# Kernel optimization log

Hardware: AMD Instinct MI355X
Metric: run time of the kernel (lower is better)

The kernel has to match this reference:

```python
"""Hybrid streaming encoder trunk, one inference step for two request groups sharing weights.

Each of DEPTH layers (parallel head groups, Hymba-style):
  h = RMSNorm(x)
  z = h @ w_in                      # one combined projection, columns split [conv GLU value | conv GLU gate | pool input]
  conv group (Conformer conv module): GLU -> causal depthwise conv (width 31) -> LayerNorm over channels -> swish
  pool group (multi-scale PoolFormer): 4 channel groups, trailing means over 2/4/8/16 frames minus the frame,
                                       per-group linear map, per-channel scale
  x += concat(conv_out, pool_out) @ w_out   # one output projection (also the conv module's last pointwise map)
  x += relu(RMSNorm(x) @ w_ff1)^2 @ w_ff2   # squared-ReLU MLP
  x += sigmoid(RMSNorm(x) @ w_gate) * (p[i] @ w_ple)   # per-layer input embedding
final RMSNorm.

Inputs:
  x_prompt (BATCH, SEQ, D_MODEL), x_sample (DEC_BATCH, DEC_SEQ, D_MODEL)
  p_prompt (DEPTH, BATCH, SEQ, PLE_DIM), p_sample (DEPTH, DEC_BATCH, DEC_SEQ, PLE_DIM)
  cache_conv (DEPTH, DEC_BATCH, CONV_WIDTH-1, D_CONV): last 30 GLU-output rows per layer
  cache_pool (DEPTH, DEC_BATCH, MAX_POOL-1, D_POOL): last 15 pool-input rows per layer
Returns the tuple
  (y_prompt (BATCH, SEQ, D_MODEL),
   y_sample (DEC_BATCH, DEC_SEQ, D_MODEL),
   new_conv_prompt (DEPTH, BATCH, CONV_WIDTH-1, D_CONV),
   new_pool_prompt (DEPTH, BATCH, MAX_POOL-1, D_POOL),
   new_conv_sample (DEPTH, DEC_BATCH, CONV_WIDTH-1, D_CONV),
   new_pool_sample (DEPTH, DEC_BATCH, MAX_POOL-1, D_POOL))
"""
import jax, jax.numpy as jnp
from jax import lax

D_MODEL = 1024
BATCH = 8
SEQ = 4096
DEPTH = 4
DEC_BATCH = 8
DEC_SEQ = 64
PAST_LEN = 2048

D_MIX = D_MODEL
D_CONV = D_MIX // 2
D_POOL = D_MIX - D_CONV
CONV_WIDTH = 31
POOL_WINDOWS = (2, 4, 8, 16)
N_POOL_GROUPS = len(POOL_WINDOWS)
POOL_GROUP = D_POOL // N_POOL_GROUPS
MAX_POOL = max(POOL_WINDOWS)
D_FF = 4 * D_MODEL
PLE_DIM = 256
EPS = 1e-6


def _rmsnorm(x, g):
    xf = x.astype(jnp.float32)
    r = xf * lax.rsqrt(jnp.mean(xf * xf, axis=-1, keepdims=True) + EPS)
    return (r * g.astype(jnp.float32)).astype(x.dtype)


def _layernorm(x, g, b):
    xf = x.astype(jnp.float32)
    mu = jnp.mean(xf, axis=-1, keepdims=True)
    var = jnp.mean(jnp.square(xf - mu), axis=-1, keepdims=True)
    y = (xf - mu) * lax.rsqrt(var + EPS) * g.astype(jnp.float32) + b.astype(jnp.float32)
    return y.astype(x.dtype)


def _layer(x, p, conv_buf, pool_buf, pos0, w_in, conv_w, conv_b, ln_g, ln_b, pool_w, pool_scale,
           w_out, g_mix, g_ffn, g_ple, w_ff1, w_ff2, w_ple, w_gate):
    B, L, _ = x.shape
    h = _rmsnorm(x, g_mix)
    z = h @ w_in
    a = z[..., :D_CONV]
    gt = z[..., D_CONV:2 * D_CONV]
    u = z[..., 2 * D_CONV:]

    c = a * jax.nn.sigmoid(gt)
    c_pad = jnp.concatenate([conv_buf.astype(c.dtype), c], axis=1)
    cv = lax.conv_general_dilated(
        c_pad, conv_w[:, None, :].astype(c.dtype), (1,), 'VALID',
        dimension_numbers=('NWC', 'WIO', 'NWC'), feature_group_count=D_CONV)
    cv = cv + conv_b
    cv = _layernorm(cv, ln_g, ln_b)
    cv = cv * jax.nn.sigmoid(cv)
    new_conv = c_pad[:, -(CONV_WIDTH - 1):]

    u_pad = jnp.concatenate([pool_buf.astype(u.dtype), u], axis=1)
    new_pool = u_pad[:, -(MAX_POOL - 1):]
    uf = u_pad.astype(jnp.float32)
    csum = jnp.concatenate([jnp.zeros((B, 1, D_POOL), jnp.float32), jnp.cumsum(uf, axis=1)], axis=1)
    csum = csum.reshape(B, L + MAX_POOL, N_POOL_GROUPS, POOL_GROUP)
    pos = pos0 + jnp.arange(L)
    means = []
    for g, w in enumerate(POOL_WINDOWS):
        s = csum[:, MAX_POOL:, g] - csum[:, MAX_POOL - w:MAX_POOL - w + L, g]
        cnt = jnp.minimum(w, pos + 1).astype(jnp.float32)
        means.append(s / cnt[None, :, None])
    pooled = jnp.stack(means, axis=2)
    d = pooled - uf[:, MAX_POOL - 1:].reshape(B, L, N_POOL_GROUPS, POOL_GROUP)
    pm = jnp.einsum('blgc,gcd->blgd', d.astype(x.dtype), pool_w).reshape(B, L, D_POOL) * pool_scale

    x = x + jnp.concatenate([cv.astype(x.dtype), pm.astype(x.dtype)], axis=-1) @ w_out

    h2 = _rmsnorm(x, g_ffn)
    x = x + jnp.square(jax.nn.relu(h2 @ w_ff1)) @ w_ff2

    gate = jax.nn.sigmoid(_rmsnorm(x, g_ple) @ w_gate)
    x = x + gate * (p @ w_ple)
    return x, new_conv, new_pool


def _trunk(x, p, conv_bufs, pool_bufs, pos0, w_in, conv_w, conv_b, ln_g, ln_b, pool_w, pool_scale,
           w_out, g_mix, g_ffn, g_ple, w_ff1, w_ff2, w_ple, w_gate, g_final):
    new_convs, new_pools = [], []
    for i in range(DEPTH):
        x, nc, npl = _layer(x, p[i], conv_bufs[i], pool_bufs[i], pos0, w_in[i], conv_w[i], conv_b[i],
                            ln_g[i], ln_b[i], pool_w[i], pool_scale[i], w_out[i], g_mix[i], g_ffn[i],
                            g_ple[i], w_ff1[i], w_ff2[i], w_ple[i], w_gate[i])
        new_convs.append(nc)
        new_pools.append(npl)
    return _rmsnorm(x, g_final), jnp.stack(new_convs, 0), jnp.stack(new_pools, 0)


def setup_inputs(seed: int = 0) -> dict:
    key = jax.random.key(seed)
    ks = jax.random.split(key, 24)
    f32 = jnp.float32
    nrm = lambda k, s, sc: (jax.random.normal(k, s, f32) * sc).astype(f32)
    return {
        "x_prompt": nrm(ks[0], (BATCH, SEQ, D_MODEL), 1.0),
        "x_sample": nrm(ks[1], (DEC_BATCH, DEC_SEQ, D_MODEL), 1.0),
        "p_prompt": nrm(ks[2], (DEPTH, BATCH, SEQ, PLE_DIM), 1.0),
        "p_sample": nrm(ks[3], (DEPTH, DEC_BATCH, DEC_SEQ, PLE_DIM), 1.0),
        "cache_conv": nrm(ks[4], (DEPTH, DEC_BATCH, CONV_WIDTH - 1, D_CONV), 1.0),
        "cache_pool": nrm(ks[5], (DEPTH, DEC_BATCH, MAX_POOL - 1, D_POOL), 1.0),
        "w_in": nrm(ks[6], (DEPTH, D_MODEL, 2 * D_CONV + D_POOL), D_MODEL ** -0.5),
        "conv_w": nrm(ks[7], (DEPTH, CONV_WIDTH, D_CONV), CONV_WIDTH ** -0.5),
        "conv_b": nrm(ks[8], (DEPTH, D_CONV), 0.02),
        "ln_g": 1.0 + nrm(ks[9], (DEPTH, D_CONV), 0.05),
        "ln_b": nrm(ks[10], (DEPTH, D_CONV), 0.02),
        "pool_w": nrm(ks[11], (DEPTH, N_POOL_GROUPS, POOL_GROUP, POOL_GROUP), POOL_GROUP ** -0.5),
        "pool_scale": 1.0 + nrm(ks[12], (DEPTH, D_POOL), 0.05),
        "w_out": nrm(ks[13], (DEPTH, D_MIX, D_MODEL), D_MIX ** -0.5),
        "g_mix": 1.0 + nrm(ks[14], (DEPTH, D_MODEL), 0.05),
        "g_ffn": 1.0 + nrm(ks[15], (DEPTH, D_MODEL), 0.05),
        "g_ple": 1.0 + nrm(ks[16], (DEPTH, D_MODEL), 0.05),
        "w_ff1": nrm(ks[17], (DEPTH, D_MODEL, D_FF), D_MODEL ** -0.5),
        "w_ff2": nrm(ks[18], (DEPTH, D_FF, D_MODEL), D_FF ** -0.5),
        "w_ple": nrm(ks[19], (DEPTH, PLE_DIM, D_MODEL), PLE_DIM ** -0.5),
        "w_gate": nrm(ks[20], (DEPTH, D_MODEL, D_MODEL), D_MODEL ** -0.5),
        "g_final": 1.0 + nrm(ks[21], (D_MODEL,), 0.05),
    }


def reference(x_prompt, x_sample, p_prompt, p_sample, cache_conv, cache_pool, w_in, conv_w, conv_b,
              ln_g, ln_b, pool_w, pool_scale, w_out, g_mix, g_ffn, g_ple, w_ff1, w_ff2, w_ple, w_gate,
              g_final):
    B = x_prompt.shape[0]
    zero_conv = jnp.zeros((DEPTH, B, CONV_WIDTH - 1, D_CONV), x_prompt.dtype)
    zero_pool = jnp.zeros((DEPTH, B, MAX_POOL - 1, D_POOL), x_prompt.dtype)
    y_prompt, new_conv_prompt, new_pool_prompt = _trunk(
        x_prompt, p_prompt, zero_conv, zero_pool, 0, w_in, conv_w, conv_b, ln_g, ln_b, pool_w,
        pool_scale, w_out, g_mix, g_ffn, g_ple, w_ff1, w_ff2, w_ple, w_gate, g_final)
    y_sample, new_conv_sample, new_pool_sample = _trunk(
        x_sample, p_sample, cache_conv, cache_pool, PAST_LEN, w_in, conv_w, conv_b, ln_g, ln_b, pool_w,
        pool_scale, w_out, g_mix, g_ffn, g_ple, w_ff1, w_ff2, w_ple, w_gate, g_final)
    return (y_prompt, y_sample, new_conv_prompt, new_pool_prompt, new_conv_sample, new_pool_sample)
```

## Files before the change

kernel.hip:

```cpp
#include <hip/hip_runtime.h>
#include <hip/hip_cooperative_groups.h>
#include <cstdio>
#include <cstdint>
namespace cg = cooperative_groups;
namespace pg8 {
#define PG8_LAS __attribute__((address_space(3)))
typedef unsigned short bf16_t;
typedef short bf16x8 __attribute__((ext_vector_type(8)));
typedef float f32x4 __attribute__((ext_vector_type(4)));
typedef unsigned u32x4 __attribute__((ext_vector_type(4)));
constexpr int BM = 256, BK = 64, HALF = 128, HTB = HALF * BK * 2  , STAGE_BYTES = 8 * HTB, NXCD = 8, WGM = 8;

__host__ __device__ __forceinline__ int lds_byte(int r, int c) { const int st = (r >> 4) * 2 + (c >> 5), rr = r & 15, cc = c & 31, ob = rr * 64 + cc * 2; return st * 1024 + (ob ^ (((ob >> 9) & 1) << 5)); }
__host__ __device__ __forceinline__ void stage_rc(int b, int& R, int& C) { const int st = b / 1024, sb = b % 1024, swz = sb ^ (((sb >> 9) & 1) << 5); R = (st >> 1) * 16 + swz / 64; C = (st & 1) * 32 + (swz % 64) / 2; }
__host__ __device__ __forceinline__ int perm32(int rho) { const int n = rho >> 4, i = rho & 15; return 8 * (i >> 2) + 4 * n + (i & 3); }

struct Unit { int pm, pn; };
struct Gemm { const bf16_t* A; const bf16_t* Bt; int M, N, K; };

struct StaticOrder {
    int nM, nN, nwg, G, c;
    __host__ __device__ void init(int M, int N, int G_, int c_) { nM = M / BM; nN = N / BM; nwg = nM * nN; G = G_; c = c_; }
    __host__ __device__ bool next(int i, Unit& u) const {
        const long L = (long)i * G + c; if (L >= nwg) return false;
        int wgid = (int)L; { const int q = nwg / NXCD, r = nwg % NXCD, xcd = wgid % NXCD, off = wgid / NXCD; wgid = (xcd < r ? xcd * (q + 1) : r * (q + 1) + (xcd - r) * q) + off; }
        const int nig = WGM * nN, gid = wgid / nig, fm = gid * WGM, gsz = (nM - fm) < WGM ? (nM - fm) : WGM;
        u.pm = fm + ((wgid % nig) % gsz); u.pn = (wgid % nig) / gsz; return true;
    }
    __device__ __forceinline__ void a_ready(const Unit&) const {}
    __device__ __forceinline__ void done(const Unit&) const {}
};
constexpr int E_MP = 32768;
__device__ __forceinline__ unsigned cvt_pk_bf16(float lo, float hi) { unsigned r; asm volatile("v_cvt_pk_bf16_f32 %0, %1, %2" : "=v"(r) : "v"(lo), "v"(hi)); return r; }
__device__ __forceinline__ float sigm(float x) { return __builtin_amdgcn_rcpf(1.0f + __expf(-x)); }
__device__ __forceinline__ u32x4 pack8(const f32x4 v0, const f32x4 v1) { u32x4 w; w.x = cvt_pk_bf16(v0[0], v0[1]); w.y = cvt_pk_bf16(v0[2], v0[3]); w.z = cvt_pk_bf16(v1[0], v1[1]); w.w = cvt_pk_bf16(v1[2], v1[3]); return w; }
typedef unsigned long long ssq_t;
__device__ __forceinline__ float rs_of(const ssq_t* ssq, int r) { return rsqrtf((float)ssq[r] * (1.0f / (1024.0f * 1048576.0f)) + 1e-6f); }
__device__ __forceinline__ float rs_from(ssq_t v) { return rsqrtf((float)v * (1.0f / (1024.0f * 1048576.0f)) + 1e-6f); }
__device__ __forceinline__ void ssq_add(ssq_t* p, float ss) { atomicAdd(p, (ssq_t)(ss * 1048576.0f)); }

struct EpiGLU {
    static constexpr bool PERM = true, AFTER_DRAIN = false;
    bf16_t* C; bf16_t* U; const ssq_t* ssq;
    __device__ __forceinline__ void operator()(const f32x4 (&acc)[2][2][4][2], const Unit& u, int wr, int wc, int fr0, int fq0) const {
        int fr = fr0, fq = fq0; asm volatile("" : "+v"(fr), "+v"(fq));
        const int row0 = u.pm * BM + wr * 64 + fr;
        if (u.pn < 4) {
            const int ch0 = u.pn * 128 + wc * 32 + 8 * fq;
#pragma unroll
            for (int ai = 0; ai < 2; ++ai)
#pragma unroll
                for (int m = 0; m < 4; ++m) { const int r = row0 + ai * HALF + m * 16; const float rsv = rs_of(ssq, r);
                    f32x4 c0, c1;
#pragma unroll
                    for (int j = 0; j < 4; ++j) { c0[j] = (acc[ai][0][m][0][j] * rsv) * sigm(acc[ai][1][m][0][j] * rsv); c1[j] = (acc[ai][0][m][1][j] * rsv) * sigm(acc[ai][1][m][1][j] * rsv); }
                    *(u32x4*)(C + (size_t)r * 512 + ch0) = pack8(c0, c1); }
        } else {
            const int uc0 = (u.pn - 4) * 256 + wc * 32 + 8 * fq;
#pragma unroll
            for (int ai = 0; ai < 2; ++ai)
#pragma unroll
                for (int m = 0; m < 4; ++m) { const int r = row0 + ai * HALF + m * 16; const float rsv = rs_of(ssq, r);
#pragma unroll
                    for (int bj = 0; bj < 2; ++bj) *(u32x4*)(U + (size_t)r * 512 + uc0 + bj * HALF) = pack8(acc[ai][bj][m][0] * rsv, acc[ai][bj][m][1] * rsv); }
        }
    }
};
__device__ __forceinline__ void unpack8(const u32x4 w, f32x4& a, f32x4& b) {
    a[0] = __uint_as_float(w.x << 16); a[1] = __uint_as_float(w.x & 0xffff0000u); a[2] = __uint_as_float(w.y << 16); a[3] = __uint_as_float(w.y & 0xffff0000u);
    b[0] = __uint_as_float(w.z << 16); b[1] = __uint_as_float(w.z & 0xffff0000u); b[2] = __uint_as_float(w.w << 16); b[3] = __uint_as_float(w.w & 0xffff0000u); }
__device__ __forceinline__ float sumsq8(const f32x4 a, const f32x4 b) { return (a[0] * a[0] + a[1] * a[1]) + (a[2] * a[2] + a[3] * a[3]) + (b[0] * b[0] + b[1] * b[1]) + (b[2] * b[2] + b[3] * b[3]); }
__device__ __forceinline__ void ssq_add8(ssq_t* ssq_out, const float (&ss)[8], int row0, int fr, int fq) {
#pragma unroll
    for (int e = 0; e < 2; ++e) { const float v = fq == 0 ? ss[e] : (fq == 1 ? ss[2 + e] : (fq == 2 ? ss[4 + e] : ss[6 + e])); const int idx = 2 * fq + e;
        ssq_add(ssq_out + row0 + (idx >> 2) * HALF + (idx & 3) * 16, v); }
}
struct EpiRes {
    static constexpr bool PERM = true, AFTER_DRAIN = false;
    const bf16_t* base; bf16_t* XB; ssq_t* ssq_out;
    __device__ __forceinline__ void operator()(const f32x4 (&acc)[2][2][4][2], const Unit& u, int wr, int wc, int fr0, int fq0) const {
        int fr = fr0, fq = fq0; asm volatile("" : "+v"(fr), "+v"(fq));
        const int row0 = u.pm * BM + wr * 64 + fr, col0 = u.pn * BM + wc * 32 + 8 * fq;
        float ssv[8];
        u32x4 bw[2][4][2];
#pragma unroll
        for (int m = 0; m < 4; ++m)
#pragma unroll
            for (int bj = 0; bj < 2; ++bj) bw[0][m][bj] = *(const u32x4*)(base + (size_t)(row0 + m * 16) * 1024 + col0 + bj * HALF);
#pragma unroll
        for (int m = 0; m < 2; ++m)
#pragma unroll
            for (int bj = 0; bj < 2; ++bj) bw[1][m][bj] = *(const u32x4*)(base + (size_t)(row0 + HALF + m * 16) * 1024 + col0 + bj * HALF);
        __builtin_amdgcn_sched_barrier(0);
#pragma unroll
        for (int ai = 0; ai < 2; ++ai) {
#pragma unroll
            for (int m = 0; m < 4; ++m) { const int r = row0 + ai * HALF + m * 16; float ss = 0.f;
#pragma unroll
                for (int bj = 0; bj < 2; ++bj) { const size_t off = (size_t)r * 1024 + col0 + bj * HALF;
                    f32x4 b0, b1; unpack8(bw[ai][m][bj], b0, b1);
                    const u32x4 w = pack8(b0 + acc[ai][bj][m][0], b1 + acc[ai][bj][m][1]); *(u32x4*)(XB + off) = w;
                    unpack8(w, b0, b1); ss += sumsq8(b0, b1); }
                ss += __shfl_xor(ss, 16); ss += __shfl_xor(ss, 32);
                ssv[ai * 4 + m] = ss;
                if (ai == 0 && m == 1) {
                    __builtin_amdgcn_sched_barrier(0);
#pragma unroll
                    for (int m2 = 2; m2 < 4; ++m2)
#pragma unroll
                        for (int bj = 0; bj < 2; ++bj) bw[1][m2][bj] = *(const u32x4*)(base + (size_t)(row0 + HALF + m2 * 16) * 1024 + col0 + bj * HALF);
                    __builtin_amdgcn_sched_barrier(0); } }
        }
        ssq_add8(ssq_out, ssv, u.pm * BM + wr * 64 + fr, fr, fq);
        __builtin_amdgcn_sched_barrier(0);
    }
};
struct EpiRelu2 {
    static constexpr bool PERM = true, AFTER_DRAIN = false;
    bf16_t* H; const ssq_t* ssq;
    __device__ __forceinline__ void operator()(const f32x4 (&acc)[2][2][4][2], const Unit& u, int wr, int wc, int fr0, int fq0) const {
        int fr = fr0, fq = fq0; asm volatile("" : "+v"(fr), "+v"(fq));
        const int row0 = u.pm * BM + wr * 64 + fr, col0 = u.pn * BM + wc * 32 + 8 * fq;
#pragma unroll
        for (int ai = 0; ai < 2; ++ai)
#pragma unroll
            for (int m = 0; m < 4; ++m) { const int r = row0 + ai * HALF + m * 16; const float rsv = rs_of(ssq, r);
#pragma unroll
                for (int bj = 0; bj < 2; ++bj) { f32x4 v0 = acc[ai][bj][m][0] * rsv, v1 = acc[ai][bj][m][1] * rsv;
#pragma unroll
                    for (int j = 0; j < 4; ++j) { v0[j] = fmaxf(v0[j], 0.f); v1[j] = fmaxf(v1[j], 0.f); }
                    *(u32x4*)(H + (size_t)r * 4096 + col0 + bj * HALF) = pack8(v0 * v0, v1 * v1); } }
    }
};
struct EpiQ {
    static constexpr bool PERM = true, AFTER_DRAIN = false;
    bf16_t* Q;
    __device__ __forceinline__ void operator()(const f32x4 (&acc)[2][2][4][2], const Unit& u, int wr, int wc, int fr0, int fq0) const {
        int fr = fr0, fq = fq0; asm volatile("" : "+v"(fr), "+v"(fq));
        const int row0 = u.pm * BM + wr * 64 + fr, col0 = u.pn * BM + wc * 32 + 8 * fq;
#pragma unroll
        for (int ai = 0; ai < 2; ++ai)
#pragma unroll
            for (int m = 0; m < 4; ++m) { const int r = row0 + ai * HALF + m * 16;
#pragma unroll
                for (int bj = 0; bj < 2; ++bj) *(u32x4*)(Q + (size_t)r * 1024 + col0 + bj * HALF) = pack8(acc[ai][bj][m][0], acc[ai][bj][m][1]); }
    }
};
struct EpiGate {
    static constexpr bool PERM = true, AFTER_DRAIN = false;
    const bf16_t* Q; const bf16_t* XBin; bf16_t* XBout; const ssq_t* ssq; ssq_t* ssq_out;
    __device__ __forceinline__ void operator()(const f32x4 (&acc)[2][2][4][2], const Unit& u, int wr, int wc, int fr0, int fq0) const {
        int fr = fr0, fq = fq0; asm volatile("" : "+v"(fr), "+v"(fq));
        const int row0 = u.pm * BM + wr * 64 + fr, col0 = u.pn * BM + wc * 32 + 8 * fq;
        float ssv[8];
#pragma unroll
        for (int ai = 0; ai < 2; ++ai) {
            u32x4 qw[4][2], xw[4][2]; ssq_t sq[4];
#pragma unroll
            for (int m = 0; m < 4; ++m) { sq[m] = ssq[row0 + ai * HALF + m * 16];
#pragma unroll
                for (int bj = 0; bj < 2; ++bj) { const size_t off = (size_t)(row0 + ai * HALF + m * 16) * 1024 + col0 + bj * HALF; qw[m][bj] = *(const u32x4*)(Q + off); xw[m][bj] = *(const u32x4*)(XBin + off); } }
            __builtin_amdgcn_sched_barrier(0);
#pragma unroll
            for (int m = 0; m < 4; ++m) { const int r = row0 + ai * HALF + m * 16; const float rsv = rsqrtf((float)sq[m] * (1.0f / (1024.0f * 1048576.0f)) + 1e-6f); float ss = 0.f;
#pragma unroll
                for (int bj = 0; bj < 2; ++bj) { const size_t off = (size_t)r * 1024 + col0 + bj * HALF;
                    f32x4 q0, q1, x0, x1; unpack8(qw[m][bj], q0, q1); unpack8(xw[m][bj], x0, x1);
                    f32x4 o0, o1;
#pragma unroll
                    for (int j = 0; j < 4; ++j) { o0[j] = x0[j] + sigm(acc[ai][bj][m][0][j] * rsv) * q0[j]; o1[j] = x1[j] + sigm(acc[ai][bj][m][1][j] * rsv) * q1[j]; }
                    const u32x4 w = pack8(o0, o1); *(u32x4*)(XBout + off) = w;
                    unpack8(w, o0, o1); ss += sumsq8(o0, o1); }
                ss += __shfl_xor(ss, 16); ss += __shfl_xor(ss, 32);
                ssv[ai * 4 + m] = ss; }
            __builtin_amdgcn_sched_barrier(0);
        }
        ssq_add8(ssq_out, ssv, row0, fr, fq);
    }
};
template <class Epi, class Sched, bool ALIGN_EPI = false, bool SP2 = false>
__device__ __forceinline__ void gemm_phase(PG8_LAS unsigned char* lds, const Gemm g, const Sched& S, const Epi& E) {
    int tid_ = threadIdx.x; asm volatile("" : "+v"(tid_));
    const int tid = tid_, wid = __builtin_amdgcn_readfirstlane(tid >> 6), lane = tid & 63, wr = wid >> 2, wc = wid & 3, fr = lane & 15, fq = lane >> 4;
    int K_ = g.K; asm volatile("" : "+s"(K_));
    const int K = K_, nt = K / BK;
    unsigned voffA[2], voffB[2];
#pragma unroll
    for (int i = 0; i < 2; ++i) { int R, C; stage_rc(tid * 16 + i * 8192, R, C); const int Rb = Epi::PERM ? ((R & ~31) + perm32(R & 31)) : R;
        voffA[i] = (unsigned)(R * K + C) * 2u; voffB[i] = (unsigned)(Rb * K + C) * 2u; }
    const size_t kstep = (size_t)(BK * 2);
    const size_t hstep = (size_t)HALF * K * 2;
    const size_t tstep = 2 * hstep;
    const unsigned ldsw = (unsigned)wid * 1024u;
    const int aoff = lds_byte(wr * 64 + fr, fq * 8), boff = lds_byte(wc * 32 + fr, fq * 8);
#define PG8_SA(b, h) (((b) * 2 + (h)) * HTB)
#define PG8_SB(b, h) ((4 + (b) * 2 + (h)) * HTB)
#define PG8_STAGE(bufoff, gbase, voff) do { _Pragma("unroll") for (int _i = 0; _i < 2; ++_i) \
        __builtin_amdgcn_global_load_lds((const unsigned*)((const char*)(gbase) + (voff)[_i]), (PG8_LAS unsigned*)(lds + (bufoff) + ldsw + _i * 8192), 16, 0, 0); } while (0)
#define PG8_LDA(dst, b, h) do { _Pragma("unroll") for (int m = 0; m < 4; ++m) _Pragma("unroll") for (int k = 0; k < 2; ++k) dst[m][k] = *(const PG8_LAS bf16x8*)(lds + PG8_SA(b, h) + aoff + m * 2048 + k * 1024); } while (0)
#define PG8_LDB(dst, b, h) do { _Pragma("unroll") for (int n = 0; n < 2; ++n) _Pragma("unroll") for (int k = 0; k < 2; ++k) dst[n][k] = *(const PG8_LAS bf16x8*)(lds + PG8_SB(b, h) + boff + n * 2048 + k * 1024); } while (0)
#define PG8_MMA(ai, bj, At, Bt) do { __builtin_amdgcn_s_setprio(1); _Pragma("unroll") for (int m = 0; m < 4; ++m) _Pragma("unroll") for (int n = 0; n < 2; ++n) _Pragma("unroll") for (int k = 0; k < 2; ++k) \
        acc[ai][bj][m][n] = __builtin_amdgcn_mfma_f32_16x16x32_bf16(Bt[n][k], At[m][k], acc[ai][bj][m][n], 0, 0, 0); __builtin_amdgcn_s_setprio(0); } while (0)
#define PG8_WAIT_V(n) asm volatile("s_waitcnt vmcnt(" #n ")" ::: "memory")
#define PG8_WAIT_L(n) asm volatile("s_waitcnt lgkmcnt(" #n ")" ::: "memory")
#define PG8_BAR __builtin_amdgcn_s_barrier()
#define PG8_SCHED __builtin_amdgcn_sched_barrier(0)
    Unit cur, nxt; int ui = 0;
    if (!S.next(0, cur)) return;
    f32x4 acc[2][2][4][2];
#pragma unroll
    for (int a = 0; a < 2; ++a)
#pragma unroll
        for (int b = 0; b < 2; ++b)
#pragma unroll
            for (int m = 0; m < 4; ++m)
#pragma unroll
                for (int n = 0; n < 2; ++n) acc[a][b][m][n] = (f32x4){0.f, 0.f, 0.f, 0.f};
    bf16x8 At[4][2], B0[2][2], B1[2][2];
    const char* cA = (const char*)g.A + (size_t)cur.pm * tstep; const char* cB = (const char*)g.Bt + (size_t)cur.pn * tstep;
    S.a_ready(cur);
    if constexpr (SP2) {
        PG8_STAGE(PG8_SB(0, 0), cB, voffB); PG8_STAGE(PG8_SB(0, 1), cB + hstep, voffB); PG8_STAGE(PG8_SA(0, 0), cA, voffA); PG8_STAGE(PG8_SA(0, 1), cA + hstep, voffA);
        if (wr == 1) PG8_BAR;
        PG8_WAIT_V(2); PG8_BAR;
        PG8_STAGE(PG8_SB(1, 0), cB + kstep, voffB); PG8_STAGE(PG8_SA(1, 0), cA + kstep, voffA); PG8_STAGE(PG8_SB(1, 1), cB + hstep + kstep, voffB);
        PG8_WAIT_V(6); PG8_BAR;
    } else {
        PG8_STAGE(PG8_SB(0, 0), cB, voffB); PG8_STAGE(PG8_SA(0, 0), cA, voffA); PG8_STAGE(PG8_SB(0, 1), cB + hstep, voffB); PG8_STAGE(PG8_SA(0, 1), cA + hstep, voffA);
        if (wr == 1) PG8_BAR;
        PG8_WAIT_V(4); PG8_BAR;
        PG8_STAGE(PG8_SB(1, 0), cB + kstep, voffB); PG8_STAGE(PG8_SA(1, 0), cA + kstep, voffA); PG8_STAGE(PG8_SB(1, 1), cB + hstep + kstep, voffB);
        PG8_WAIT_V(6); PG8_BAR;
    }
    for (;;) {
        const bool has_next = S.next(ui + 1, nxt);
        const char* nA = has_next ? (const char*)g.A + (size_t)nxt.pm * tstep : cA; const char* nB = has_next ? (const char*)g.Bt + (size_t)nxt.pn * tstep : cB;
        for (int t = 0; t < nt; t += 2) {
            const bool last = (t == nt - 2);
            const char* a1 = cA + (size_t)(t + 1) * kstep;
            const char* a2 = last ? nA : cA + (size_t)(t + 2) * kstep; const char* b2 = last ? nB : cB + (size_t)(t + 2) * kstep;
            const char* a3 = a2 + kstep; const char* b3 = b2 + kstep;
            if (last && has_next) S.a_ready(nxt);
            if constexpr (SP2) {
            PG8_LDB(B0, 0, 0); PG8_LDB(B1, 0, 1); PG8_SCHED; PG8_LDA(At, 0, 0); PG8_STAGE(PG8_SA(1, 1), a1 + hstep, voffA);
            PG8_WAIT_V(8); PG8_WAIT_L(0); PG8_BAR; PG8_MMA(0, 0, At, B0); PG8_MMA(0, 1, At, B1); PG8_BAR; PG8_SCHED;
            PG8_LDA(At, 0, 1); PG8_STAGE(PG8_SB(0, 0), b2, voffB); PG8_STAGE(PG8_SB(0, 1), b2 + hstep, voffB); PG8_STAGE(PG8_SA(0, 0), a2, voffA);
            PG8_WAIT_V(8); PG8_WAIT_L(0); PG8_BAR; PG8_MMA(1, 0, At, B0); PG8_MMA(1, 1, At, B1); PG8_BAR; PG8_SCHED;
            PG8_LDB(B0, 1, 0); PG8_LDB(B1, 1, 1); PG8_SCHED; PG8_LDA(At, 1, 0); PG8_STAGE(PG8_SA(0, 1), a2 + hstep, voffA);
            PG8_WAIT_V(8); PG8_WAIT_L(0); PG8_BAR; PG8_MMA(0, 0, At, B0); PG8_MMA(0, 1, At, B1); PG8_BAR; PG8_SCHED;
            PG8_LDA(At, 1, 1); PG8_STAGE(PG8_SB(1, 0), b3, voffB); PG8_STAGE(PG8_SB(1, 1), b3 + hstep, voffB); PG8_STAGE(PG8_SA(1, 0), a3, voffA);
            PG8_WAIT_V(8); PG8_WAIT_L(0); PG8_BAR; PG8_MMA(1, 0, At, B0); PG8_MMA(1, 1, At, B1); PG8_BAR; PG8_SCHED;
            } else {
            PG8_LDB(B0, 0, 0); PG8_SCHED; PG8_LDA(At, 0, 0); PG8_STAGE(PG8_SA(1, 1), a1 + hstep, voffA);
            PG8_WAIT_L(8); PG8_BAR; PG8_WAIT_L(0); PG8_MMA(0, 0, At, B0); PG8_BAR; PG8_SCHED;
            PG8_LDB(B1, 0, 1); PG8_STAGE(PG8_SB(0, 0), b2, voffB);
            PG8_BAR; PG8_WAIT_L(0); PG8_MMA(0, 1, At, B1); PG8_BAR;
            PG8_LDA(At, 0, 1); PG8_STAGE(PG8_SA(0, 0), a2, voffA);
            PG8_BAR; PG8_WAIT_L(0); PG8_MMA(1, 0, At, B0); PG8_BAR; PG8_SCHED;
            PG8_STAGE(PG8_SB(0, 1), b2 + hstep, voffB);
            PG8_WAIT_V(6); PG8_BAR; PG8_MMA(1, 1, At, B1); PG8_BAR;
            PG8_LDB(B0, 1, 0); PG8_SCHED; PG8_LDA(At, 1, 0); PG8_STAGE(PG8_SA(0, 1), a2 + hstep, voffA);
            PG8_WAIT_L(8); PG8_BAR; PG8_WAIT_L(0); PG8_MMA(0, 0, At, B0); PG8_BAR; PG8_SCHED;
            PG8_LDB(B1, 1, 1); PG8_STAGE(PG8_SB(1, 0), b3, voffB);
            PG8_BAR; PG8_WAIT_L(0); PG8_MMA(0, 1, At, B1); PG8_BAR;
            PG8_LDA(At, 1, 1); PG8_STAGE(PG8_SA(1, 0), a3, voffA);
            PG8_BAR; PG8_WAIT_L(0); PG8_MMA(1, 0, At, B0); PG8_BAR; PG8_SCHED;
            PG8_STAGE(PG8_SB(1, 1), b3 + hstep, voffB);
            PG8_WAIT_V(6); PG8_BAR; PG8_MMA(1, 1, At, B1); PG8_BAR;
            }
        }
        if constexpr (ALIGN_EPI) { if (wr == 0) PG8_BAR; }
        if constexpr (!Epi::AFTER_DRAIN) { E(acc, cur, wr, wc, fr, fq); S.done(cur); }
        if (!has_next) break;
#pragma unroll
        for (int a = 0; a < 2; ++a)
#pragma unroll
            for (int b = 0; b < 2; ++b)
#pragma unroll
                for (int m = 0; m < 4; ++m)
#pragma unroll
                    for (int n = 0; n < 2; ++n) acc[a][b][m][n] = (f32x4){0.f, 0.f, 0.f, 0.f};
        cur = nxt; cA = nA; cB = nB; ++ui;
        if constexpr (ALIGN_EPI) { if (wr == 1) PG8_BAR; }
    }
    PG8_WAIT_V(0);
    if constexpr (!ALIGN_EPI) { if (wr == 0) PG8_BAR; }
    PG8_BAR;
    if constexpr (Epi::AFTER_DRAIN) { E.fused(acc, cur, wr, wc, fr, fq, lds, wid, lane); S.done(cur); }
#undef PG8_SA
#undef PG8_SB
#undef PG8_STAGE
#undef PG8_LDA
#undef PG8_LDB
#undef PG8_MMA
#undef PG8_WAIT_V
#undef PG8_WAIT_L
#undef PG8_BAR
#undef PG8_SCHED
}
}

namespace sg {
using pg8::bf16_t; using pg8::bf16x8; using pg8::f32x4; using pg8::u32x4; using pg8::ssq_t;
typedef unsigned u32x2 __attribute__((ext_vector_type(2)));
constexpr int SROW0 = 32768;
template <bool GLU> __device__ __forceinline__ int brow(int tn, int ni) {
    if (GLU) { if (tn < 16) return 256 * (tn >> 2) + 32 * (tn & 3) + (ni & 1) * 16 + (ni >> 1) * 128; return 1024 + 64 * (tn - 16) + 16 * ni; }
    return 64 * tn + 16 * ni;
}
template <bool GLU, int KS, int MI, class SE>
__device__ __forceinline__ void small_gemm(PG8_LAS unsigned char* lds, const bf16_t* A, const bf16_t* Bt, int N, int K, const SE& E, int rb = 0, int re = 1 << 20) {
    int tid_ = threadIdx.x; asm volatile("" : "+v"(tid_));
    const int tid = tid_, wid = __builtin_amdgcn_readfirstlane(tid >> 6), lane = tid & 63, fr = lane & 15, fq = lane >> 4;
    constexpr int NTM = 512 / (16 * MI), RW = 2 * MI;
    const int klen = K >> 3, kbase = wid * klen, ntn = N / 64;
    const bool xm = (gridDim.x & 7) == 0;
    const int x = xm ? (blockIdx.x & 7) : 0, slot = xm ? (blockIdx.x >> 3) : blockIdx.x, nslots = xm ? (gridDim.x >> 3) : gridDim.x, tnx = xm ? (ntn >> 3) : ntn;
    for (int rnd = rb, j = slot + rb * nslots; rnd < re && j < tnx * NTM; ++rnd, j += nslots) {
        const int tn = x * tnx + j / NTM, tm = j % NTM;
        f32x4 acc[MI][4];
#pragma unroll
        for (int mi = 0; mi < MI; ++mi)
#pragma unroll
            for (int ni = 0; ni < 4; ++ni) acc[mi][ni] = (f32x4){0.f, 0.f, 0.f, 0.f};
        const bool act = (lane >> 3) < RW; const int erow = RW * wid + (lane >> 3), ej = lane & 7;
        typename SE::Pre pre = typename SE::Pre(); if (act) pre = E.pre(SROW0 + 16 * MI * tm + erow, tn, ej);
        const bf16_t* ap = A + (size_t)(SROW0 + 16 * MI * tm + fr) * K + kbase + 8 * fq;
        const bf16_t* bp[4];
#pragma unroll
        for (int ni = 0; ni < 4; ++ni) bp[ni] = Bt + (size_t)(brow<GLU>(tn, ni) + fr) * K + kbase + 8 * fq;
        for (int kc = 0; kc < klen; kc += 32 * KS) {
            bf16x8 a[KS][MI], b[KS][4];
#pragma unroll
            for (int s = 0; s < KS; ++s) {
#pragma unroll
                for (int mi = 0; mi < MI; ++mi) a[s][mi] = *(const bf16x8*)(ap + (size_t)mi * 16 * K + kc + 32 * s);
#pragma unroll
                for (int ni = 0; ni < 4; ++ni) b[s][ni] = *(const bf16x8*)(bp[ni] + kc + 32 * s);
            }
            __builtin_amdgcn_sched_barrier(0);
#pragma unroll
            for (int s = 0; s < KS; ++s)
#pragma unroll
                for (int mi = 0; mi < MI; ++mi)
#pragma unroll
                    for (int ni = 0; ni < 4; ++ni) acc[mi][ni] = __builtin_amdgcn_mfma_f32_16x16x32_bf16(b[s][ni], a[s][mi], acc[mi][ni], 0, 0, 0);
            __builtin_amdgcn_sched_barrier(0);
        }
        PG8_LAS unsigned char* mine = lds + wid * 16384;
#pragma unroll
        for (int mi = 0; mi < MI; ++mi)
#pragma unroll
            for (int ni = 0; ni < 4; ++ni) { const int row = 16 * mi + fr, ch = 4 * ni + fq; *(PG8_LAS f32x4*)(mine + row * 256 + ((ch ^ (row & 15)) << 4)) = acc[mi][ni]; }
        __syncthreads();
        if (act) {
            const int row = erow, j8 = ej;
            const bool glu = GLU && tn < 16;
            const int c0 = glu ? j8 : 2 * j8, c1 = glu ? 8 + j8 : 2 * j8 + 1;
            f32x4 v0 = (f32x4){0.f, 0.f, 0.f, 0.f}, v1 = v0;
#pragma unroll
            for (int p = 0; p < 8; ++p) { v0 += *(const PG8_LAS f32x4*)(lds + p * 16384 + row * 256 + ((c0 ^ (row & 15)) << 4)); v1 += *(const PG8_LAS f32x4*)(lds + p * 16384 + row * 256 + ((c1 ^ (row & 15)) << 4)); }
            E(SROW0 + 16 * MI * tm + row, tn, j8, v0, v1, pre);
        }
        __syncthreads();
    }
    asm volatile("s_waitcnt vmcnt(0)" ::: "memory");
    __syncthreads();
}
using pg8::sumsq8; using pg8::unpack8;
__device__ __forceinline__ float red8(float s) { s += __shfl_xor(s, 1); s += __shfl_xor(s, 2); s += __shfl_xor(s, 4); return s; }
struct SGlu { bf16_t* C; bf16_t* U; const ssq_t* ssq; typedef ssq_t Pre;
    __device__ __forceinline__ Pre pre(int r, int, int) const { return ssq[r]; }
    __device__ __forceinline__ void operator()(int r, int tn, int j, const f32x4 v0, const f32x4 v1, const Pre& p) const { const float rsv = pg8::rs_from(p);
        if (tn < 16) { const int ch0 = 128 * (tn >> 2) + 32 * (tn & 3) + 4 * j; float c[4];
#pragma unroll
            for (int i = 0; i < 4; ++i) c[i] = (v0[i] * rsv) * pg8::sigm(v1[i] * rsv);
            u32x2 w; w.x = pg8::cvt_pk_bf16(c[0], c[1]); w.y = pg8::cvt_pk_bf16(c[2], c[3]); *(u32x2*)(C + (size_t)r * 512 + ch0) = w; }
        else *(u32x4*)(U + (size_t)r * 512 + 64 * (tn - 16) + 8 * j) = pg8::pack8(v0 * rsv, v1 * rsv); } };
struct SRes { const bf16_t* base; bf16_t* XB; ssq_t* ssq_out; typedef u32x4 Pre;
    __device__ __forceinline__ Pre pre(int r, int tn, int j) const { return *(const u32x4*)(base + (size_t)r * 1024 + 64 * tn + 8 * j); }
    __device__ __forceinline__ void operator()(int r, int tn, int j, const f32x4 v0, const f32x4 v1, const Pre& p) const { const size_t off = (size_t)r * 1024 + 64 * tn + 8 * j;
        f32x4 b0, b1; unpack8(p, b0, b1); const u32x4 w = pg8::pack8(b0 + v0, b1 + v1); *(u32x4*)(XB + off) = w; unpack8(w, b0, b1);
        const float ss = red8(sumsq8(b0, b1)); if (j == 0) pg8::ssq_add(ssq_out + r, ss); } };
struct SRelu2 { bf16_t* H; const ssq_t* ssq; typedef ssq_t Pre;
    __device__ __forceinline__ Pre pre(int r, int, int) const { return ssq[r]; }
    __device__ __forceinline__ void operator()(int r, int tn, int j, f32x4 v0, f32x4 v1, const Pre& p) const { const float rsv = pg8::rs_from(p); v0 = v0 * rsv; v1 = v1 * rsv;
#pragma unroll
        for (int i = 0; i < 4; ++i) { v0[i] = fmaxf(v0[i], 0.f); v1[i] = fmaxf(v1[i], 0.f); }
        *(u32x4*)(H + (size_t)r * 4096 + 64 * tn + 8 * j) = pg8::pack8(v0 * v0, v1 * v1); } };
struct SQ { bf16_t* Q; typedef int Pre;
    __device__ __forceinline__ Pre pre(int, int, int) const { return 0; }
    __device__ __forceinline__ void operator()(int r, int tn, int j, const f32x4 v0, const f32x4 v1, const Pre&) const { *(u32x4*)(Q + (size_t)r * 1024 + 64 * tn + 8 * j) = pg8::pack8(v0, v1); } };
struct SGate { const bf16_t* Q; const bf16_t* XBin; bf16_t* XBout; const ssq_t* ssq; ssq_t* ssq_out;
    struct Pre { u32x4 q, x; ssq_t s; };
    __device__ __forceinline__ Pre pre(int r, int tn, int j) const { const size_t off = (size_t)r * 1024 + 64 * tn + 8 * j; Pre p; p.q = *(const u32x4*)(Q + off); p.x = *(const u32x4*)(XBin + off); p.s = ssq[r]; return p; }
    __device__ __forceinline__ void operator()(int r, int tn, int j, const f32x4 v0, const f32x4 v1, const Pre& p) const { const float rsv = pg8::rs_from(p.s); const size_t off = (size_t)r * 1024 + 64 * tn + 8 * j;
        f32x4 q0, q1, x0, x1; unpack8(p.q, q0, q1); unpack8(p.x, x0, x1);
        f32x4 o0, o1;
#pragma unroll
        for (int i = 0; i < 4; ++i) { o0[i] = x0[i] + pg8::sigm(v0[i] * rsv) * q0[i]; o1[i] = x1[i] + pg8::sigm(v1[i] * rsv) * q1[i]; }
        const u32x4 w = pg8::pack8(o0, o1); *(u32x4*)(XBout + off) = w; unpack8(w, o0, o1);
// ... 251 lines not shown
#define XB_SPIN(cond, bar) do { unsigned _sp = 0; while (cond) { __builtin_amdgcn_s_sleep(1); \
    if ((++_sp & 255u) == 0u) { if (xb_ld(&(bar)[XB_TMO])) break; if (_sp > XB_SPIN_CAP) { atomicAdd(&(bar)[XB_TMO], 1u); break; } } } } while (0)

struct XcdBarrier {
    unsigned* bar; unsigned x;
    volatile LAS unsigned* st;
};

__device__ __forceinline__ XcdBarrier xcd_barrier_post(unsigned* bar, volatile LAS unsigned* st) {
    XcdBarrier b; b.bar = bar; b.x = xb_xcc_id(); b.st = st;
    if (threadIdx.x == 0) (void)xb_add(&bar[XB_XCNT(b.x)], 1u);
    return b;
}
__device__ __forceinline__ void xcd_barrier_complete(unsigned* bar, unsigned x, unsigned& nloc, unsigned& nx) {
    const unsigned G = gridDim.x * gridDim.y * gridDim.z;
    unsigned sum, cnt, mine, sp = 0u;
    for (;;) {
        sum = 0u; cnt = 0u; mine = 0u;
#pragma unroll
        for (unsigned j = 0; j < 16; ++j) { const unsigned c = xb_ld(&bar[XB_XCNT(j)]); sum += c; cnt += (c > 0u) ? 1u : 0u; mine = (j == x) ? c : mine; }
        if (sum == G) break;
        __builtin_amdgcn_s_sleep(1);
        if ((++sp & 255u) == 0u) { if (xb_ld(&bar[XB_TMO])) break; if (sp > XB_SPIN_CAP) { atomicAdd(&bar[XB_TMO], 1u); break; } }
    }
    nloc = mine > 0u ? mine : 1u; nx = cnt > 0u ? cnt : 1u;
}

__device__ __forceinline__ void xcd_barrier(const XcdBarrier& b) {
    asm volatile("s_waitcnt vmcnt(0)" ::: "memory");
    __syncthreads();
    if (threadIdx.x == 0) {
        unsigned* bar = b.bar;
        __builtin_amdgcn_s_waitcnt(0);
        unsigned nloc = b.st[0], nx = b.st[1];
        if (nloc == 0u) { xcd_barrier_complete(bar, b.x, nloc, nx); b.st[0] = nloc; b.st[1] = nx; }
        const unsigned old = xb_add(&bar[XB_XSUB(b.x)], 1u);
        const unsigned gen = old / nloc;
        if (old + 1u == (gen + 1u) * nloc) {
            __builtin_amdgcn_fence(__ATOMIC_RELEASE, "agent");
            asm volatile("s_waitcnt vmcnt(0)" ::: "memory");
            const unsigned og = xb_add(&bar[XB_TOP], 1u);
            const unsigned tg = og / nx;
            if (og + 1u == (tg + 1u) * nx) xb_add(&bar[XB_TOPGEN], 1u);
            else XB_SPIN(xb_ld(&bar[XB_TOPGEN]) == tg, bar);
            __builtin_amdgcn_fence(__ATOMIC_ACQUIRE, "agent");
            xb_add(&bar[XB_XGEN(b.x)], 1u);
            asm volatile("s_waitcnt vmcnt(0)" ::: "memory");
        } else {
            XB_SPIN(xb_ld(&bar[XB_XGEN(b.x)]) == gen, bar);
            __builtin_amdgcn_fence(__ATOMIC_ACQUIRE, "agent");
            asm volatile("s_waitcnt vmcnt(0)" ::: "memory");
        }
    }
    __syncthreads();
}

__global__ void __launch_bounds__(NTHR, 2) mk_fwd(Args a) {
    extern __shared__ __attribute__((aligned(16))) unsigned char lds_raw[];
    LAS unsigned char* lds = (LAS unsigned char*)lds_raw;
    cg::grid_group grid = cg::this_grid();
    volatile LAS unsigned* MISC = (volatile LAS unsigned*)(lds + MISC_OFF);
    if (threadIdx.x < 32) MISC[threadIdx.x] = 0u;
    __syncthreads();
    const XcdBarrier bar = xcd_barrier_post((unsigned*)(a.ws + WS_CTL), MISC + 8);
#define GRID_BAR() xcd_barrier(bar)
    unsigned char* ws = a.ws;
    pg8::ssq_t* ssq = (pg8::ssq_t*)(ws + WS_SSQ); float* X = a.out;
    bf16* XB = (bf16*)(ws + WS_XB); bf16* XA = (bf16*)(ws + WS_R + R_XA);
    bf16* Cb = (bf16*)(ws + WS_R + R_C); bf16* Ub = (bf16*)(ws + WS_R + R_U); bf16* MIX = (bf16*)(ws + WS_R + R_MIX); bf16* Qb = (bf16*)(ws + WS_R + R_Q); bf16* Hb = (bf16*)(ws + WS_R);
    const int G = gridDim.x, c = blockIdx.x;
#ifndef REP_B
#define REP_B 1
#endif
#ifndef REP_D
#define REP_D 1
#endif
#ifndef REP_S
#define REP_S 1
#endif
    prologue(a, lds);
    asm volatile("s_waitcnt vmcnt(0) lgkmcnt(0)" ::: "memory"); __syncthreads();
    grid.sync();
    __builtin_amdgcn_fence(__ATOMIC_ACQUIRE, "agent"); asm volatile("s_waitcnt vmcnt(0)" ::: "memory"); __syncthreads();
    const int alt = c & 1, cls3 = (c & 7) % 3;
#pragma unroll 1
    for (int l = 0; l < DEPTH; ++l) {
        const unsigned char* wl = ws + WS_W + (size_t)l * WL_STRIDE;
#pragma unroll 1
        for (int st = 0; st < 2; ++st) {
            if ((st ^ alt) == 0) { pg8::Gemm g{XA, (const bf16*)(wl + WL_IN), MT, NIN, DM}; pg8::StaticOrder S; S.init(MP, NIN, G, c);
                pg8::EpiGLU E{Cb, Ub, ssq + (size_t)(3 * l) * MT};
                pg8::gemm_phase<pg8::EpiGLU, pg8::StaticOrder, true, true>(lds, g, S, E); }
            else { sg::SGlu SE{Cb, Ub, ssq + (size_t)(3 * l) * MT}; sg::small_gemm<true, 4, 4, sg::SGlu>(lds, XA, (const bf16*)(wl + WL_IN), NIN, DM, SE); } }
        GRID_BAR();
        phase_b(a, l, lds);
        GRID_BAR();
#pragma unroll 1
        for (int st = 0; st < 2; ++st) {
            if ((st ^ alt) == 0) { pg8::Gemm g{MIX, (const bf16*)(wl + WL_OUT), MT, DM, DM}; pg8::StaticOrder S; S.init(MP, DM, G, c);
                pg8::EpiRes E{XA, XB, ssq + (size_t)(3 * l + 1) * MT};
                pg8::gemm_phase<pg8::EpiRes, pg8::StaticOrder, true, true>(lds, g, S, E); }
            else { sg::SRes SE{XA, XB, ssq + (size_t)(3 * l + 1) * MT}; sg::small_gemm<false, 4, 2, sg::SRes>(lds, MIX, (const bf16*)(wl + WL_OUT), DM, DM, SE); } }
        GRID_BAR();
#pragma unroll 1
        for (int st = 0; st < 3; ++st) {
            if (st == 1) { pg8::Gemm g{XB, (const bf16*)(wl + WL_FF1), MT, DFF, DM}; pg8::StaticOrder S; S.init(MP, DFF, G, c);
                pg8::EpiRelu2 E{Hb, ssq + (size_t)(3 * l + 1) * MT};
                pg8::gemm_phase<pg8::EpiRelu2, pg8::StaticOrder, true, true>(lds, g, S, E); }
            else { sg::SRelu2 SE{Hb, ssq + (size_t)(3 * l + 1) * MT}; sg::small_gemm<false, 4, 4, sg::SRelu2>(lds, XB, (const bf16*)(wl + WL_FF1), DFF, DM, SE, st == 0 ? 0 : cls3, st == 0 ? cls3 : (1 << 20)); } }
        GRID_BAR();
#pragma unroll 1
        for (int st = 0; st < 2; ++st) {
            if ((st ^ alt) == 0) { pg8::Gemm g{Hb, (const bf16*)(wl + WL_FF2), MT, DM, DFF}; pg8::StaticOrder S; S.init(MP, DM, G, c);
                pg8::EpiRes E{XB, XB, ssq + (size_t)(3 * l + 2) * MT};
                pg8::gemm_phase<pg8::EpiRes, pg8::StaticOrder, true, true>(lds, g, S, E); }
            else { sg::SRes SE{XB, XB, ssq + (size_t)(3 * l + 2) * MT}; sg::small_gemm<false, 4, 2, sg::SRes>(lds, Hb, (const bf16*)(wl + WL_FF2), DM, DFF, SE); } }
        GRID_BAR();
#pragma unroll 1
        for (int st = 0; st < 4; ++st) { const int op = (st + 2 * alt) & 3;
            if (op == 0) { pg8::Gemm g{(const bf16*)(ws + WS_PB) + (size_t)l * MT * PLE, (const bf16*)(wl + WL_PLE), MT, DM, PLE}; pg8::StaticOrder S; S.init(MP, DM, G, c);
                pg8::EpiQ E{Qb};
                pg8::gemm_phase<pg8::EpiQ, pg8::StaticOrder, true, true>(lds, g, S, E); }
            else if (op == 1) { pg8::Gemm g{XB, (const bf16*)(wl + WL_GATE), MT, DM, DM}; pg8::StaticOrder S; S.init(MP, DM, G, c);
                pg8::EpiGate E{Qb, XB, XA, ssq + (size_t)(3 * l + 2) * MT, ssq + (size_t)(3 * l + 3) * MT};
                pg8::gemm_phase<pg8::EpiGate, pg8::StaticOrder, true, true>(lds, g, S, E); }
            else if (op == 2) { sg::SQ SE{Qb}; sg::small_gemm<false, 1, 2, sg::SQ>(lds, (const bf16*)(ws + WS_PB) + (size_t)l * MT * PLE, (const bf16*)(wl + WL_PLE), DM, PLE, SE); }
            else { sg::SGate SE{Qb, XB, XA, ssq + (size_t)(3 * l + 2) * MT, ssq + (size_t)(3 * l + 3) * MT}; sg::small_gemm<false, 4, 2, sg::SGate>(lds, XB, (const bf16*)(wl + WL_GATE), DM, DM, SE); } }
        GRID_BAR();
    }
    { const int lane = threadIdx.x & 63, gw = blockIdx.x * NWAVES + (threadIdx.x >> 6), NGW = G * NWAVES; const pg8::ssq_t* sq = ssq + (size_t)12 * MT; const float* gf = a.in[I_GFINAL];
      for (int r0 = gw; r0 < MT; r0 += 2 * NGW) {
          v4u xw[2][2]; float rsv[2];
#pragma unroll
          for (int u = 0; u < 2; ++u) { const int r = r0 + u * NGW; if (r < MT) { rsv[u] = pg8::rs_of(sq, r); const v4u* xr = (const v4u*)(XA + (size_t)r * DM); xw[u][0] = xr[lane]; xw[u][1] = xr[lane + 64]; } }
#pragma unroll
          for (int u = 0; u < 2; ++u) { const int r = r0 + u * NGW; if (r < MT) { f32x4* yr = (f32x4*)(X + (size_t)r * DM);
#pragma unroll
              for (int j = 0; j < 2; ++j) { f32x4 v0, v1; pg8::unpack8(xw[u][j], v0, v1); const f32x4 g0 = *((const f32x4*)gf + 2 * (lane + 64 * j)), g1 = *((const f32x4*)gf + 2 * (lane + 64 * j) + 1);
                  yr[2 * (lane + 64 * j)] = v0 * rsv[u] * g0; yr[2 * (lane + 64 * j) + 1] = v1 * rsv[u] * g1; } } } } }
}

extern "C" void kernel_launch(void* const* d_in, const int* in_sizes, int n_in, void* d_out, int out_size, void* d_ws, size_t ws_size, hipStream_t stream) {
    static int grid = 0;
    if (grid == 0) {
        if (n_in != 22 || in_sizes[0] != MP * DM || (size_t)out_size != OUT_END || ws_size < WS_END) { fprintf(stderr, "kernel_launch: unexpected shapes (n_in %d, in0 %d, out %d, ws %zu; need ws >= %zu); nothing launched\n", n_in, n_in > 0 ? in_sizes[0] : -1, out_size, ws_size, (size_t)WS_END); grid = -1; return; }
        int dev = 0, cus = 0, per_cu = 0;
        if (hipGetDevice(&dev) != hipSuccess || hipDeviceGetAttribute(&cus, hipDeviceAttributeMultiprocessorCount, dev) != hipSuccess) { grid = -1; return; }
        if (hipFuncSetAttribute((const void*)mk_fwd, hipFuncAttributeMaxDynamicSharedMemorySize, LDS_BYTES) != hipSuccess) { fprintf(stderr, "kernel_launch: hipFuncSetAttribute failed\n"); grid = -1; return; }
        if (hipOccupancyMaxActiveBlocksPerMultiprocessor(&per_cu, (const void*)mk_fwd, NTHR, LDS_BYTES) != hipSuccess || per_cu < 1) { fprintf(stderr, "kernel_launch: occupancy query says %d\n", per_cu); per_cu = 1; }
        (void)hipGetLastError();
        grid = cus;
    }
    if (grid < 0) return;
    (void)hipMemsetAsync((char*)d_ws + WS_CTL, 0, CTL_ZERO_BYTES, stream);
    Args a{};
    for (int i = 0; i < 22; ++i) a.in[i] = (const float*)d_in[i];
    a.out = (float*)d_out; a.ws = (unsigned char*)d_ws;
    void* args[] = {&a};
    hipError_t e = hipLaunchCooperativeKernel((const void*)mk_fwd, dim3(grid), dim3(NTHR), args, LDS_BYTES, stream);
    if (e != hipSuccess) fprintf(stderr, "kernel_launch: cooperative launch failed: %s (grid %d)\n", hipGetErrorString(e), grid);
}
```

Measured before the change: 3.897 ms.

## Preload FF1 RMSNorm scales into LDS and simplify ssq atomics and FF1 scheduling

Before the FF1 GEMM phase, each block computes rsqrt scales for the rows of its first eight tiles and stores them in LDS, so the ReLU² epilogue reads from LDS instead of doing global loads and rsqrt per row. The residual and gate epilogues now issue each row's sum-of-squares atomic right after its shuffle reduction, replacing the batched ssq_add8 at the end. The FF1 small/large GEMM interleave drops the three-way split by cls3 and uses the same alternating order as the other phases. The trade-offs are an extra block-wide sync and LDS space at RS_OFF, plus a different overlap between the decode and prompt GEMMs.

```diff
diff --git a/kernel.hip b/kernel.hip
--- a/kernel.hip
+++ b/kernel.hip
@@ -39,6 +39,15 @@
 __device__ __forceinline__ float rs_from(ssq_t v) { return rsqrtf((float)v * (1.0f / (1024.0f * 1048576.0f)) + 1e-6f); }
 __device__ __forceinline__ void ssq_add(ssq_t* p, float ss) { atomicAdd(p, (ssq_t)(ss * 1048576.0f)); }
 
+constexpr int RS_SLOTS = 8, RS_OFF = 131072 + 2048;
+template <class Sched> __device__ __forceinline__ void rs_preload(PG8_LAS float* rsl, const ssq_t* ssq, const Sched& S, int tid) {
+    if (tid < 256) { ssq_t v[RS_SLOTS]; Unit u;
+#pragma unroll
+        for (int i = 0; i < RS_SLOTS; ++i) v[i] = S.next(i, u) ? ssq[u.pm * BM + tid] : (ssq_t)0;
+#pragma unroll
+        for (int i = 0; i < RS_SLOTS; ++i) rsl[i * 256 + tid] = rs_from(v[i]); }
+    __syncthreads();
+}
 struct EpiGLU {
     static constexpr bool PERM = true, AFTER_DRAIN = false;
     bf16_t* C; bf16_t* U; const ssq_t* ssq;
@@ -70,18 +79,12 @@
     a[0] = __uint_as_float(w.x << 16); a[1] = __uint_as_float(w.x & 0xffff0000u); a[2] = __uint_as_float(w.y << 16); a[3] = __uint_as_float(w.y & 0xffff0000u);
     b[0] = __uint_as_float(w.z << 16); b[1] = __uint_as_float(w.z & 0xffff0000u); b[2] = __uint_as_float(w.w << 16); b[3] = __uint_as_float(w.w & 0xffff0000u); }
 __device__ __forceinline__ float sumsq8(const f32x4 a, const f32x4 b) { return (a[0] * a[0] + a[1] * a[1]) + (a[2] * a[2] + a[3] * a[3]) + (b[0] * b[0] + b[1] * b[1]) + (b[2] * b[2] + b[3] * b[3]); }
-__device__ __forceinline__ void ssq_add8(ssq_t* ssq_out, const float (&ss)[8], int row0, int fr, int fq) {
-#pragma unroll
-    for (int e = 0; e < 2; ++e) { const float v = fq == 0 ? ss[e] : (fq == 1 ? ss[2 + e] : (fq == 2 ? ss[4 + e] : ss[6 + e])); const int idx = 2 * fq + e;
-        ssq_add(ssq_out + row0 + (idx >> 2) * HALF + (idx & 3) * 16, v); }
-}
 struct EpiRes {
     static constexpr bool PERM = true, AFTER_DRAIN = false;
     const bf16_t* base; bf16_t* XB; ssq_t* ssq_out;
     __device__ __forceinline__ void operator()(const f32x4 (&acc)[2][2][4][2], const Unit& u, int wr, int wc, int fr0, int fq0) const {
         int fr = fr0, fq = fq0; asm volatile("" : "+v"(fr), "+v"(fq));
         const int row0 = u.pm * BM + wr * 64 + fr, col0 = u.pn * BM + wc * 32 + 8 * fq;
-        float ssv[8];
         u32x4 bw[2][4][2];
 #pragma unroll
         for (int m = 0; m < 4; ++m)
@@ -102,7 +105,7 @@
                     const u32x4 w = pack8(b0 + acc[ai][bj][m][0], b1 + acc[ai][bj][m][1]); *(u32x4*)(XB + off) = w;
                     unpack8(w, b0, b1); ss += sumsq8(b0, b1); }
                 ss += __shfl_xor(ss, 16); ss += __shfl_xor(ss, 32);
-                ssv[ai * 4 + m] = ss;
+                if (fq == 0) ssq_add(ssq_out + r, ss);
                 if (ai == 0 && m == 1) {
                     __builtin_amdgcn_sched_barrier(0);
 #pragma unroll
@@ -111,20 +114,20 @@
                         for (int bj = 0; bj < 2; ++bj) bw[1][m2][bj] = *(const u32x4*)(base + (size_t)(row0 + HALF + m2 * 16) * 1024 + col0 + bj * HALF);
                     __builtin_amdgcn_sched_barrier(0); } }
         }
-        ssq_add8(ssq_out, ssv, u.pm * BM + wr * 64 + fr, fr, fq);
         __builtin_amdgcn_sched_barrier(0);
     }
 };
 struct EpiRelu2 {
     static constexpr bool PERM = true, AFTER_DRAIN = false;
-    bf16_t* H; const ssq_t* ssq;
+    bf16_t* H; const ssq_t* ssq; const PG8_LAS float* rsl; mutable int ui;
     __device__ __forceinline__ void operator()(const f32x4 (&acc)[2][2][4][2], const Unit& u, int wr, int wc, int fr0, int fq0) const {
         int fr = fr0, fq = fq0; asm volatile("" : "+v"(fr), "+v"(fq));
         const int row0 = u.pm * BM + wr * 64 + fr, col0 = u.pn * BM + wc * 32 + 8 * fq;
+        const int slot = ui; ++ui;
 #pragma unroll
         for (int ai = 0; ai < 2; ++ai)
 #pragma unroll
-            for (int m = 0; m < 4; ++m) { const int r = row0 + ai * HALF + m * 16; const float rsv = rs_of(ssq, r);
+            for (int m = 0; m < 4; ++m) { const int r = row0 + ai * HALF + m * 16; const float rsv = slot < RS_SLOTS ? rsl[slot * 256 + ai * HALF + wr * 64 + m * 16 + fr] : rs_of(ssq, r);
 #pragma unroll
                 for (int bj = 0; bj < 2; ++bj) { f32x4 v0 = acc[ai][bj][m][0] * rsv, v1 = acc[ai][bj][m][1] * rsv;
 #pragma unroll
@@ -152,7 +155,6 @@
     __device__ __forceinline__ void operator()(const f32x4 (&acc)[2][2][4][2], const Unit& u, int wr, int wc, int fr0, int fq0) const {
         int fr = fr0, fq = fq0; asm volatile("" : "+v"(fr), "+v"(fq));
         const int row0 = u.pm * BM + wr * 64 + fr, col0 = u.pn * BM + wc * 32 + 8 * fq;
-        float ssv[8];
 #pragma unroll
         for (int ai = 0; ai < 2; ++ai) {
             u32x4 qw[4][2], xw[4][2]; ssq_t sq[4];
@@ -172,10 +174,9 @@
                     const u32x4 w = pack8(o0, o1); *(u32x4*)(XBout + off) = w;
                     unpack8(w, o0, o1); ss += sumsq8(o0, o1); }
                 ss += __shfl_xor(ss, 16); ss += __shfl_xor(ss, 32);
-                ssv[ai * 4 + m] = ss; }
+                if (fq == 0) ssq_add(ssq_out + r, ss); }
             __builtin_amdgcn_sched_barrier(0);
         }
-        ssq_add8(ssq_out, ssv, row0, fr, fq);
     }
 };
 template <class Epi, class Sched, bool ALIGN_EPI = false, bool SP2 = false>
@@ -309,14 +310,14 @@
     return 64 * tn + 16 * ni;
 }
 template <bool GLU, int KS, int MI, class SE>
-__device__ __forceinline__ void small_gemm(PG8_LAS unsigned char* lds, const bf16_t* A, const bf16_t* Bt, int N, int K, const SE& E, int rb = 0, int re = 1 << 20) {
+__device__ __forceinline__ void small_gemm(PG8_LAS unsigned char* lds, const bf16_t* A, const bf16_t* Bt, int N, int K, const SE& E) {
     int tid_ = threadIdx.x; asm volatile("" : "+v"(tid_));
     const int tid = tid_, wid = __builtin_amdgcn_readfirstlane(tid >> 6), lane = tid & 63, fr = lane & 15, fq = lane >> 4;
     constexpr int NTM = 512 / (16 * MI), RW = 2 * MI;
     const int klen = K >> 3, kbase = wid * klen, ntn = N / 64;
     const bool xm = (gridDim.x & 7) == 0;
     const int x = xm ? (blockIdx.x & 7) : 0, slot = xm ? (blockIdx.x >> 3) : blockIdx.x, nslots = xm ? (gridDim.x >> 3) : gridDim.x, tnx = xm ? (ntn >> 3) : ntn;
-    for (int rnd = rb, j = slot + rb * nslots; rnd < re && j < tnx * NTM; ++rnd, j += nslots) {
+    for (int j = slot; j < tnx * NTM; j += nslots) {
         const int tn = x * tnx + j / NTM, tm = j % NTM;
         f32x4 acc[MI][4];
 #pragma unroll
@@ -734,7 +735,7 @@
     asm volatile("s_waitcnt vmcnt(0) lgkmcnt(0)" ::: "memory"); __syncthreads();
     grid.sync();
     __builtin_amdgcn_fence(__ATOMIC_ACQUIRE, "agent"); asm volatile("s_waitcnt vmcnt(0)" ::: "memory"); __syncthreads();
-    const int alt = c & 1, cls3 = (c & 7) % 3;
+    const int alt = c & 1;
 #pragma unroll 1
     for (int l = 0; l < DEPTH; ++l) {
         const unsigned char* wl = ws + WS_W + (size_t)l * WL_STRIDE;
@@ -755,11 +756,13 @@
             else { sg::SRes SE{XA, XB, ssq + (size_t)(3 * l + 1) * MT}; sg::small_gemm<false, 4, 2, sg::SRes>(lds, MIX, (const bf16*)(wl + WL_OUT), DM, DM, SE); } }
         GRID_BAR();
 #pragma unroll 1
-        for (int st = 0; st < 3; ++st) {
-            if (st == 1) { pg8::Gemm g{XB, (const bf16*)(wl + WL_FF1), MT, DFF, DM}; pg8::StaticOrder S; S.init(MP, DFF, G, c);
-                pg8::EpiRelu2 E{Hb, ssq + (size_t)(3 * l + 1) * MT};
+        for (int st = 0; st < 2; ++st) {
+            if ((st ^ alt) == 0) { pg8::Gemm g{XB, (const bf16*)(wl + WL_FF1), MT, DFF, DM}; pg8::StaticOrder S; S.init(MP, DFF, G, c);
+                int tidp = threadIdx.x; asm volatile("" : "+v"(tidp));
+                pg8::rs_preload((LAS float*)(lds + pg8::RS_OFF), ssq + (size_t)(3 * l + 1) * MT, S, tidp);
+                pg8::EpiRelu2 E{Hb, ssq + (size_t)(3 * l + 1) * MT, (const LAS float*)(lds + pg8::RS_OFF), 0};
                 pg8::gemm_phase<pg8::EpiRelu2, pg8::StaticOrder, true, true>(lds, g, S, E); }
-            else { sg::SRelu2 SE{Hb, ssq + (size_t)(3 * l + 1) * MT}; sg::small_gemm<false, 4, 4, sg::SRelu2>(lds, XB, (const bf16*)(wl + WL_FF1), DFF, DM, SE, st == 0 ? 0 : cls3, st == 0 ? cls3 : (1 << 20)); } }
+            else { sg::SRelu2 SE{Hb, ssq + (size_t)(3 * l + 1) * MT}; sg::small_gemm<false, 4, 4, sg::SRelu2>(lds, XB, (const bf16*)(wl + WL_FF1), DFF, DM, SE); } }
         GRID_BAR();
 #pragma unroll 1
         for (int st = 0; st < 2; ++st) {
```

Result: no change. 3.879 ms (median of 2 runs) (-0.5%).
